# Performance work log

Measured on AMD Instinct MI355X. Metric: run time of the kernel, lower is better.

## Reference

```python
import math
import jax, jax.numpy as jnp
from jax import lax

D_MODEL = 1024
BATCH = 16
SEQ = 256
DEPTH = 2
DEC_BATCH = 4
DEC_SEQ = 2048

GRID_W = 64
N_DIR = 2
S5_WIDTH = D_MODEL // 2
S5_GROUP_CH = 16
S5_GROUPS = S5_WIDTH // S5_GROUP_CH
S5_STATE = 64
GLA_WIDTH = D_MODEL // 2
GLA_HEADS = 4
GLA_DV = GLA_WIDTH // GLA_HEADS
GLA_DK = GLA_DV // 2
GLA_KEY_WIDTH = GLA_HEADS * GLA_DK
GLA_GATE_RANK = 16
GLA_GATE_NORM = 16.0
GLA_CHUNK = 32
EPS = 1e-6
IN_WIDTHS = (S5_WIDTH, S5_WIDTH, GLA_KEY_WIDTH, GLA_KEY_WIDTH, GLA_WIDTH, GLA_WIDTH, GLA_GATE_RANK, D_MODEL, D_MODEL)
D_IN = sum(IN_WIDTHS)


def rmsnorm(x, g):
    xf = x.astype(jnp.float32)
    y = xf * lax.rsqrt(jnp.mean(xf * xf, axis=-1, keepdims=True) + EPS)
    return (y * g.astype(jnp.float32)).astype(x.dtype)


def _split_points():
    pts, acc = [], 0
    for w in IN_WIDTHS[:-1]:
        acc += w
        pts.append(acc)
    return pts


def grid_pos_embed(length, dim, dtype):
    rows = length // GRID_W
    quarter = dim // 4
    freqs = jnp.exp(-math.log(10000.0) * jnp.arange(quarter, dtype=jnp.float32) / quarter)

    def sincos(pos):
        ang = pos.astype(jnp.float32)[:, None] * freqs[None, :]
        return jnp.concatenate([jnp.sin(ang), jnp.cos(ang)], axis=-1)

    er = sincos(jnp.arange(rows))
    ec = sincos(jnp.arange(GRID_W))
    pe = jnp.concatenate([jnp.broadcast_to(er[:, None, :], (rows, GRID_W, dim // 2)),
                          jnp.broadcast_to(ec[None, :, :], (rows, GRID_W, dim // 2))], axis=-1)
    return pe.reshape(rows * GRID_W, dim).astype(dtype)


def _lin_combine(e1, e2):
    a1, b1 = e1
    a2, b2 = e2
    return a2 * a1, a2 * b1 + b2


def s5_direction(u, lam_re, lam_im, log_dt, b_c, h0):
    lam = lax.complex(lam_re.astype(jnp.float32), lam_im.astype(jnp.float32))
    dt = jnp.exp(log_dt.astype(jnp.float32))[:, None]
    a_bar = jnp.exp(lam * dt)
    b_bar = ((a_bar - 1.0) / lam)[..., None] * b_c
    bu = jnp.einsum('gpc,blgc->blgp', b_bar, u.astype(jnp.complex64))
    bu = bu.at[:, 0].add(a_bar[None] * h0)
    a = jnp.broadcast_to(a_bar, bu.shape)
    _, h = lax.associative_scan(_lin_combine, (a, bu), axis=1)
    return h


def s5_branch(u, p, h0_re, h0_im):
    bsz, length, _ = u.shape
    uf = u.astype(jnp.float32).reshape(bsz, length, S5_GROUPS, S5_GROUP_CH)
    b_c = lax.complex(p['s5_b_re'].astype(jnp.float32), p['s5_b_im'].astype(jnp.float32))
    c_c = lax.complex(p['s5_c_re'].astype(jnp.float32), p['s5_c_im'].astype(jnp.float32))
    h0 = lax.complex(h0_re.astype(jnp.float32), h0_im.astype(jnp.float32))
    h_f = s5_direction(uf, p['s5_lam_re'][0], p['s5_lam_im'][0], p['s5_log_dt'][0], b_c, h0[:, 0])
    h_b = jnp.flip(s5_direction(jnp.flip(uf, 1), p['s5_lam_re'][1], p['s5_lam_im'][1],
                                p['s5_log_dt'][1], b_c, h0[:, 1]), 1)
    y = jnp.einsum('gcp,blgp->blgc', c_c, h_f + h_b).real.reshape(bsz, length, S5_WIDTH)
    y = y + p['s5_d'].astype(jnp.float32) * uf.reshape(bsz, length, S5_WIDTH)
    y = jax.nn.gelu(y).astype(u.dtype)
    y = y * jax.nn.sigmoid(y @ p['w_glu'] + p['b_glu'])
    h_final = jnp.stack([h_f[:, -1], h_b[:, 0]], axis=1)
    return y, h_final.real, h_final.imag


def gla_chunked(q, k, v, g, s0):
    bsz, length, nh, dk = q.shape
    dv = v.shape[-1]
    n = length // GLA_CHUNK
    q = q.astype(jnp.float32).reshape(bsz, n, GLA_CHUNK, nh, dk)
    k = k.astype(jnp.float32).reshape(bsz, n, GLA_CHUNK, nh, dk)
    v = v.astype(jnp.float32).reshape(bsz, n, GLA_CHUNK, nh, dv)
    g = g.astype(jnp.float32).reshape(bsz, n, GLA_CHUNK, nh, dk)
    b = jnp.cumsum(g, axis=2)
    b_last = b[:, :, -1]
    causal = jnp.tril(jnp.ones((GLA_CHUNK, GLA_CHUNK), dtype=bool))[None, None, :, :, None, None]
    diff = b[:, :, :, None] - b[:, :, None, :]
    decay = jnp.exp(jnp.where(causal, diff, -jnp.inf))
    scores = jnp.einsum('bnihd,bnijhd,bnjhd->bnhij', q, decay, k)
    o_intra = jnp.einsum('bnhij,bnjhe->bnihe', scores, v)
    k_to_end = k * jnp.exp(b_last[:, :, None] - b)
    u_chunk = jnp.einsum('bnjhd,bnjhe->bnhde', k_to_end, v)
    a_chunk = jnp.exp(b_last)

    def step(s, inp):
        a_c, u_c = inp
        return a_c[..., None] * s + u_c, s

    s_final, s_start = lax.scan(step, s0.astype(jnp.float32),
                                (jnp.moveaxis(a_chunk, 1, 0), jnp.moveaxis(u_chunk, 1, 0)))
    s_start = jnp.moveaxis(s_start, 0, 1)
    o_inter = jnp.einsum('bnihd,bnhde->bnihe', q * jnp.exp(b), s_start)
    o = (o_intra + o_inter).reshape(bsz, length, nh, dv)
    return o, s_final


def gla_branch(q_in, k_in, v_in, g_low, p, s0):
    bsz, length, _ = q_in.shape
    q = q_in.reshape(bsz, length, GLA_HEADS, GLA_DK) * (GLA_DK ** -0.5)
    k = k_in.reshape(bsz, length, GLA_HEADS, GLA_DK)
    v = v_in.reshape(bsz, length, GLA_HEADS, GLA_DV)

    def log_decay(d):
        logits = (g_low @ p['gla_wg_up'][d] + p['gla_bg'][d]).astype(jnp.float32)
        return (jax.nn.log_sigmoid(logits) / GLA_GATE_NORM).reshape(bsz, length, GLA_HEADS, GLA_DK)

    o_f, s_f = gla_chunked(q, k, v, log_decay(0), s0[:, 0])
    o_b, s_b = gla_chunked(jnp.flip(q, 1), jnp.flip(k, 1), jnp.flip(v, 1), jnp.flip(log_decay(1), 1), s0[:, 1])
    o = o_f + jnp.flip(o_b, 1)
    o = rmsnorm(o, p['gla_norm_g'].reshape(GLA_HEADS, GLA_DV)).reshape(bsz, length, GLA_WIDTH)
    return o.astype(q_in.dtype), jnp.stack([s_f, s_b], axis=1)


def trunk_layer(x, cond, p, s5_re0, s5_im0, gla0):
    mod = jax.nn.silu(cond) @ p['w_mod'] + p['b_mod']
    shift, scale, gate = jnp.split(mod[:, None, :], 3, axis=-1)
    h = rmsnorm(x, p['norm_g']) * (1.0 + scale) + shift
    proj = h @ p['w_in']
    u_a, gate_a, q, k, v, gate_b, g_low, m_a, m_b = jnp.split(proj, _split_points(), axis=-1)
    y_a, s5_re, s5_im = s5_branch(u_a, p, s5_re0, s5_im0)
    y_a = y_a * jax.nn.silu(gate_a)
    y_b, gla_s = gla_branch(q, k, v, g_low, p, gla0)
    y_b = y_b * jax.nn.silu(gate_b)
    merged = jax.nn.sigmoid(m_a) * (y_a @ p['w_pa']) + jax.nn.sigmoid(m_b) * (y_b @ p['w_pb'])
    x = x + gate * (merged @ p['w_o'])
    return x, s5_re, s5_im, gla_s


def setup_inputs(seed: int = 0) -> dict:
    key = jax.random.key(seed)
    ks = jax.random.split(key, 32)
    nrm = lambda i, shape, s=1.0: s * jax.random.normal(ks[i], shape, jnp.float32)
    d = D_MODEL
    lam_im_base = math.pi * jnp.arange(S5_STATE, dtype=jnp.float32)
    return {
        'x_prompt': nrm(0, (BATCH, SEQ, d)),
        'x_sample': nrm(1, (DEC_BATCH, DEC_SEQ, d)),
        'c': nrm(2, (DEC_BATCH, d)),
        'state_s5_re': nrm(3, (DEC_BATCH, DEPTH, N_DIR, S5_GROUPS, S5_STATE), 0.3),
        'state_s5_im': nrm(4, (DEC_BATCH, DEPTH, N_DIR, S5_GROUPS, S5_STATE), 0.3),
        'state_gla': nrm(5, (DEC_BATCH, DEPTH, N_DIR, GLA_HEADS, GLA_DK, GLA_DV), 0.3),
        'c_ctx': nrm(6, (d,)),
        'norm_g': 1.0 + nrm(7, (DEPTH, d), 0.02),
        'w_mod': nrm(8, (DEPTH, d, 3 * d), d ** -0.5),
        'b_mod': nrm(9, (DEPTH, 3 * d), 0.02),
        'w_in': nrm(10, (DEPTH, d, D_IN), d ** -0.5),
        'gla_wg_up': nrm(11, (DEPTH, N_DIR, GLA_GATE_RANK, GLA_KEY_WIDTH), GLA_GATE_RANK ** -0.5),
        'gla_bg': nrm(12, (DEPTH, N_DIR, GLA_KEY_WIDTH), 0.1),
        'gla_norm_g': 1.0 + nrm(13, (DEPTH, GLA_WIDTH), 0.02),
        's5_lam_re': -0.5 + nrm(14, (DEPTH, N_DIR, S5_GROUPS, S5_STATE), 0.01),
        's5_lam_im': lam_im_base + nrm(15, (DEPTH, N_DIR, S5_GROUPS, S5_STATE), 0.01),
        's5_log_dt': jax.random.uniform(ks[16], (DEPTH, N_DIR, S5_GROUPS), jnp.float32,
                                        math.log(1e-3), math.log(1e-1)),
        's5_b_re': nrm(17, (DEPTH, S5_GROUPS, S5_STATE, S5_GROUP_CH), (2 * S5_GROUP_CH) ** -0.5),
        's5_b_im': nrm(18, (DEPTH, S5_GROUPS, S5_STATE, S5_GROUP_CH), (2 * S5_GROUP_CH) ** -0.5),
        's5_c_re': nrm(19, (DEPTH, S5_GROUPS, S5_GROUP_CH, S5_STATE), S5_STATE ** -0.5),
        's5_c_im': nrm(20, (DEPTH, S5_GROUPS, S5_GROUP_CH, S5_STATE), S5_STATE ** -0.5),
        's5_d': nrm(21, (DEPTH, S5_WIDTH)),
        'w_glu': nrm(22, (DEPTH, S5_WIDTH, S5_WIDTH), S5_WIDTH ** -0.5),
        'b_glu': nrm(23, (DEPTH, S5_WIDTH), 0.02),
        'w_pa': nrm(24, (DEPTH, S5_WIDTH, d), S5_WIDTH ** -0.5),
        'w_pb': nrm(25, (DEPTH, GLA_WIDTH, d), GLA_WIDTH ** -0.5),
        'w_o': nrm(26, (DEPTH, d, d), d ** -0.5),
        'final_norm_g': 1.0 + nrm(27, (d,), 0.02),
    }


def reference(x_prompt, x_sample, c, state_s5_re, state_s5_im, state_gla, c_ctx, norm_g, w_mod, b_mod,
              w_in, gla_wg_up, gla_bg, gla_norm_g, s5_lam_re, s5_lam_im, s5_log_dt, s5_b_re, s5_b_im,
              s5_c_re, s5_c_im, s5_d, w_glu, b_glu, w_pa, w_pb, w_o, final_norm_g):
    bp = x_prompt.shape[0]
    xp = x_prompt
    xs = x_sample + grid_pos_embed(x_sample.shape[1], D_MODEL, x_sample.dtype)[None]
    zero_s5 = jnp.zeros((bp, N_DIR, S5_GROUPS, S5_STATE), jnp.float32)
    zero_gla = jnp.zeros((bp, N_DIR, GLA_HEADS, GLA_DK, GLA_DV), jnp.float32)
    cond_ctx = c_ctx[None]
    new_re, new_im, new_gla = [], [], []
    for l in range(DEPTH):
        p = {'norm_g': norm_g[l], 'w_mod': w_mod[l], 'b_mod': b_mod[l], 'w_in': w_in[l],
             'gla_wg_up': gla_wg_up[l], 'gla_bg': gla_bg[l], 'gla_norm_g': gla_norm_g[l],
             's5_lam_re': s5_lam_re[l], 's5_lam_im': s5_lam_im[l], 's5_log_dt': s5_log_dt[l],
             's5_b_re': s5_b_re[l], 's5_b_im': s5_b_im[l], 's5_c_re': s5_c_re[l], 's5_c_im': s5_c_im[l],
             's5_d': s5_d[l], 'w_glu': w_glu[l], 'b_glu': b_glu[l], 'w_pa': w_pa[l], 'w_pb': w_pb[l],
             'w_o': w_o[l]}
        xp, re_l, im_l, gla_l = trunk_layer(xp, cond_ctx, p, zero_s5, zero_s5, zero_gla)
        new_re.append(re_l)
        new_im.append(im_l)
        new_gla.append(gla_l)
        xs, _, _, _ = trunk_layer(xs, c, p, state_s5_re[:, l], state_s5_im[:, l], state_gla[:, l])
    y_prompt = rmsnorm(xp, final_norm_g)
    y_sample = rmsnorm(xs, final_norm_g)
    new_s5_re = jnp.stack(new_re, axis=1).astype(x_prompt.dtype)
    new_s5_im = jnp.stack(new_im, axis=1).astype(x_prompt.dtype)
    new_gla_state = jnp.stack(new_gla, axis=1).astype(x_prompt.dtype)
    return (y_prompt, y_sample, new_s5_re, new_s5_im, new_gla_state)
```

## Files before the change

kernel.hip:

```cpp
#include <hip/hip_runtime.h>
#include <hip/hip_cooperative_groups.h>
#include <stdint.h>
#include <math.h>
#include <stdio.h>
namespace cg = cooperative_groups;

#ifndef REP_PREP
#define REP_PREP 0
#endif
#ifndef REP_GIN
#define REP_GIN 0
#endif
#ifndef REP_X1
#define REP_X1 0
#endif
#ifndef REP_X2
#define REP_X2 0
#endif
#ifndef REP_Y
#define REP_Y 0
#endif
#ifndef REP_MERGE
#define REP_MERGE 0
#endif
// ... 148 lines not shown
    int r = idx >> 9, i = idx & 511;
    int pos = r < 32 ? r : r - 32;
    int q = i & 255;
    double f = exp(-log(10000.0) * (double)q / 256.0);
    double ang = (double)pos * f;
    float v = (float)((i < 256) ? sin(ang) : cos(ang));
    if (r < 32) p.pos_r[r * 512 + i] = v; else p.pos_c[(r - 32) * 512 + i] = v;
  }
  for (int it = VBID; it < 3584; it += NVB) {
    int l = it / 1792, r = it % 1792;
    if (r < 1216) {
      transpose_tile(p.w_in + (size_t)l * 1024 * DIN, 1024, DIN, p.w_inT + (size_t)l * DINP * LDH, r % 16, r / 16, sm, LDH);
    } else if (r < 1280) {
      r -= 1216;
      transpose_tile(p.w_glu + (size_t)l * 512 * 512, 512, 512, p.w_gluT + (size_t)l * 512 * 512, r % 8, r / 8, sm);
    } else if (r < 1408) {
      r -= 1280;
      transpose_tile(p.w_pa + (size_t)l * 512 * 1024, 512, 1024, p.w_paT + (size_t)l * 1024 * 512, r % 8, r / 8, sm);
    } else if (r < 1536) {
      r -= 1408;
      transpose_tile(p.w_pb + (size_t)l * 512 * 1024, 512, 1024, p.w_pbT + (size_t)l * 1024 * 512, r % 8, r / 8, sm);
    } else {
      r -= 1536;
      transpose_tile(p.w_o + (size_t)l * 1024 * 1024, 1024, 1024, p.w_oT + (size_t)l * 1024 * 1024, r % 16, r / 16, sm);
    }
  }
}

DI void phase_h(const Params& p, int l) {
  const int tid = tid_(), lane = tid & 63, w = tid >> 6;
  for (int it = VBID; it < NTOK / 4; it += NVB) {
    const int tok = it * 4 + w;
    float4 v[4];
    float* xs = p.out + (size_t)tok * D;
    if (l == 0) {
      const float* src = tok < NPROMPT ? p.x_prompt + (size_t)tok * D : p.x_sample + (size_t)(tok - NPROMPT) * D;
#pragma unroll
      for (int i = 0; i < 4; ++i) v[i] = *(const float4*)(src + lane * 4 + 256 * i);
      if (tok >= NPROMPT) {
        int t = (tok - NPROMPT) & 2047, row = t >> 6, col = t & 63;
#pragma unroll
        for (int i = 0; i < 4; ++i) {
          int d = lane * 4 + 256 * i;
          const float* pe = d < 512 ? p.pos_r + row * 512 + d : p.pos_c + col * 512 + (d - 512);
          float4 e = *(const float4*)pe;
          v[i].x += e.x; v[i].y += e.y; v[i].z += e.z; v[i].w += e.w;
        }
      }
#pragma unroll
      for (int i = 0; i < 4; ++i) *(float4*)(xs + lane * 4 + 256 * i) = v[i];
    } else {
#pragma unroll
      for (int i = 0; i < 4; ++i) v[i] = *(const float4*)(xs + lane * 4 + 256 * i);
    }
    float ss = 0.f;
#pragma unroll
    for (int i = 0; i < 4; ++i) ss += v[i].x * v[i].x + v[i].y * v[i].y + v[i].z * v[i].z + v[i].w * v[i].w;
    ss = wave_sum(ss);
    const float rstd = rsqrtf(ss * (1.f / 1024.f) + EPS);
    const float* md = p.mod + (size_t)(l * 5 + cond_of_tok(tok)) * 3072;
    const float* ng = p.norm_g + l * 1024;
#pragma unroll
    for (int i = 0; i < 4; ++i) {
      int d = lane * 4 + 256 * i;
      float4 g = *(const float4*)(ng + d);
      float4 sh = *(const float4*)(md + d);
      float4 sc = *(const float4*)(md + 1024 + d);
      {
        const float4 sh1 = *(const float4*)(md + MODH + d);
        const float4 sc1 = *(const float4*)(md + MODH + 1024 + d);
        sh.x += sh1.x; sh.y += sh1.y; sh.z += sh1.z; sh.w += sh1.w;
        sc.x += sc1.x; sc.y += sc1.y; sc.z += sc1.z; sc.w += sc1.w;
      }
      float a0 = v[i].x * rstd * g.x * (1.f + sc.x) + sh.x;
      float a1 = v[i].y * rstd * g.y * (1.f + sc.y) + sh.y;
      float a2 = v[i].z * rstd * g.z * (1.f + sc.z) + sh.z;
      float a3 = v[i].w * rstd * g.w * (1.f + sc.w) + sh.w;
      uint2 o; o.x = pack2(a0, a1); o.y = pack2(a2, a3);
      *(uint2*)(p.h + (size_t)tok * LDH + d) = o;
    }
  }
}

DI void gemm_core(const bfu* __restrict__ A, int lda, const bfu* __restrict__ B, int ldb, int K, char* smem,
                  f32x16 (&acc)[2][2]) {
  const int tid = tid_(), lane = tid & 63, w = tid >> 6, wm = w >> 1, wn = w & 1;
  const int c8 = tid & 7, r0 = tid >> 3;
  const bfu* ga = A + (size_t)r0 * lda + c8 * 8;
  const bfu* gb = B + (size_t)r0 * ldb + c8 * 8;
  const int st_off = r0 * 128 + ((c8 ^ ((r0 >> 1) & 7)) * 16);
  const int fr = lane & 31, hh = lane >> 5, fsw = (fr >> 1) & 7;
  const int a_base = (wm * 64 + fr) * 128;
  const int b_base = 16384 + (wn * 64 + fr) * 128;
  uint4 ra0, ra1, ra2, ra3, rb0, rb1, rb2, rb3, qa0, qa1, qa2, qa3, qb0, qb1, qb2, qb3;
  const int KT = K >> 6;
#define GEMM_LOADT(RA, RB, tile)                                                           \
  {                                                                                        \
    const int t_ = (tile) < KT ? (tile) : KT - 1;                                          \
    const bfu* ga_ = ga + t_ * 64; const bfu* gb_ = gb + t_ * 64;                          \
    RA##0 = *(const uint4*)(ga_);                        RB##0 = *(const uint4*)(gb_);                        \
    RA##1 = *(const uint4*)(ga_ + (size_t)32 * lda);     RB##1 = *(const uint4*)(gb_ + (size_t)32 * ldb);     \
    RA##2 = *(const uint4*)(ga_ + (size_t)64 * lda);     RB##2 = *(const uint4*)(gb_ + (size_t)64 * ldb);     \
    RA##3 = *(const uint4*)(ga_ + (size_t)96 * lda);     RB##3 = *(const uint4*)(gb_ + (size_t)96 * ldb);     \
  }
#define GEMM_STORET(buf, RA, RB)                                                           \
  {                                                                                        \
    *(uint4*)((buf) + st_off) = RA##0;          *(uint4*)((buf) + 16384 + st_off) = RB##0;          \
    *(uint4*)((buf) + st_off + 4096) = RA##1;   *(uint4*)((buf) + 16384 + st_off + 4096) = RB##1;   \
    *(uint4*)((buf) + st_off + 8192) = RA##2;   *(uint4*)((buf) + 16384 + st_off + 8192) = RB##2;   \
    *(uint4*)((buf) + st_off + 12288) = RA##3;  *(uint4*)((buf) + 16384 + st_off + 12288) = RB##3;  \
  }
#define GEMM_COMPUTE(cur)                                                                  \
  _Pragma("unroll") for (int s = 0; s < 4; ++s) {                                          \
    const int co = ((2 * s + hh) ^ fsw) * 16;                                              \
    bf16x8 a0 = *(const bf16x8*)((cur) + a_base + co);                                     \
    bf16x8 a1 = *(const bf16x8*)((cur) + a_base + 4096 + co);                              \
    bf16x8 b0 = *(const bf16x8*)((cur) + b_base + co);                                     \
    bf16x8 b1 = *(const bf16x8*)((cur) + b_base + 4096 + co);                              \
    acc[0][0] = __builtin_amdgcn_mfma_f32_32x32x16_bf16(a0, b0, acc[0][0], 0, 0, 0);       \
    acc[0][1] = __builtin_amdgcn_mfma_f32_32x32x16_bf16(a0, b1, acc[0][1], 0, 0, 0);       \
    acc[1][0] = __builtin_amdgcn_mfma_f32_32x32x16_bf16(a1, b0, acc[1][0], 0, 0, 0);       \
    acc[1][1] = __builtin_amdgcn_mfma_f32_32x32x16_bf16(a1, b1, acc[1][1], 0, 0, 0);       \
  }
  GEMM_LOADT(ra, rb, 0)
  GEMM_LOADT(qa, qb, 1)
  GEMM_STORET(smem, ra, rb)
  __syncthreads();
#pragma unroll 1
  for (int kt = 0; kt < KT; kt += 2) {
    GEMM_LOADT(ra, rb, kt + 2)
    __builtin_amdgcn_sched_barrier(0);
    GEMM_COMPUTE(smem)
    __builtin_amdgcn_sched_barrier(0);
    GEMM_STORET(smem + 32768, qa, qb)
    __syncthreads();
    GEMM_LOADT(qa, qb, kt + 3)
    __builtin_amdgcn_sched_barrier(0);
    GEMM_COMPUTE(smem + 32768)
    __builtin_amdgcn_sched_barrier(0);
    GEMM_STORET(smem, ra, rb)
    __syncthreads();
  }
}

DI void acc_zero(f32x16 (&acc)[2][2]) {
#pragma unroll
  for (int i = 0; i < 2; ++i)
#pragma unroll
    for (int j = 0; j < 2; ++j)
#pragma unroll
      for (int r = 0; r < 16; ++r) acc[i][j][r] = 0.f;
}

DI void acc_to_lds(const f32x16 (&acc)[2][2], char* smem) {
  float* sf = (float*)smem;
  const int tid = tid_(), lane = tid & 63, w = tid >> 6;
  const int rb = (w >> 1) * 64 + 4 * (lane >> 5), cb = (w & 1) * 64 + (lane & 31);
#pragma unroll
  for (int i = 0; i < 2; ++i)
#pragma unroll
    for (int j = 0; j < 2; ++j)
#pragma unroll
      for (int r = 0; r < 16; ++r)
        sf[(rb + i * 32 + (r & 3) + 8 * (r >> 2)) * 128 + cb + j * 32] = acc[i][j][r];
}
#define EPI_LDS(...)                                                             \
  {                                                                              \
    acc_to_lds(acc, smem);                                                       \
    __syncthreads();                                                             \
    _Pragma("unroll 1") for (int it_ = 0; it_ < 8; ++it_) {                      \
      const int row = (tid_() >> 4) + 16 * it_;                             \
      const int c0 = (tid_() & 15) * 8;                                     \
      float v[8];                                                                \
      {                                                                          \
        const float4 t0 = *(const float4*)(smem + (row * 128 + c0) * 4);         \
        const float4 t1 = *(const float4*)(smem + (row * 128 + c0 + 4) * 4);     \
        v[0] = t0.x; v[1] = t0.y; v[2] = t0.z; v[3] = t0.w;                      \
        v[4] = t1.x; v[5] = t1.y; v[6] = t1.z; v[7] = t1.w;                      \
      }                                                                          \
      __VA_ARGS__                                                                \
    }                                                                            \
    __syncthreads();                                                             \
  }

typedef __attribute__((ext_vector_type(4))) float f32x4;
constexpr int G_BK = 64, G_HALF = 128, G_HT = G_HALF * G_BK;
// ... 208 lines not shown
    for (int q = 0; q < 4; ++q) {
      const int t = 4 * r + q;
      const int nK = t;
      const int nE = d == 0 ? 31 - t : t;
      const int nG = d == 0 ? t + 1 : 32 - t;
      float m, s_, c_;
      m = expf(lr * dt * (float)nK); sincosf(li * dt * (float)nK, &s_, &c_);
      sAK[((d * 4 + q) * 64 + pp) * 2] = m * c_; sAK[((d * 4 + q) * 64 + pp) * 2 + 1] = m * s_;
      m = expf(lr * dt * (float)nE); sincosf(li * dt * (float)nE, &s_, &c_);
      sAE[((d * 4 + q) * 64 + pp) * 2] = m * c_; sAE[((d * 4 + q) * 64 + pp) * 2 + 1] = m * s_;
      m = expf(lr * dt * (float)nG); sincosf(li * dt * (float)nG, &s_, &c_);
      sAG[((d * 4 + q) * 64 + pp) * 2] = m * c_; sAG[((d * 4 + q) * 64 + pp) * 2 + 1] = m * s_;
    }
  } else {
    for (int idx = tid - 128; idx < 1024; idx += 128) {
      sCr[idx] = p.c_re[(size_t)(l * 32 + g) * 1024 + idx];
      sCi[idx] = p.c_im[(size_t)(l * 32 + g) * 1024 + idx];
    }
  }
  __syncthreads();
  for (int idx = tid; idx < 256 * 64; idx += 256) {
    const int row = idx >> 6, cc = idx & 63, q = cc >> 4, c = cc & 15;
    const int part = row >> 6, pp = row & 63, d = part >> 1;
    const float ar = sAE[((d * 4 + q) * 64 + pp) * 2], ai = sAE[((d * 4 + q) * 64 + pp) * 2 + 1];
    const float br = sBr[(d * 64 + pp) * 16 + c], bi = sBi[(d * 64 + pp) * 16 + c];
    const float v = (part & 1) ? (ar * bi + ai * br) : (ar * br - ai * bi);
    E[(size_t)row * 512 + (4 * r + q) * 16 + c] = f2bf(v);
  }
  for (int idx = tid; idx < 64 * 256; idx += 256) {
    const int rr = idx >> 8, col = idx & 255, q = rr >> 4, c = rr & 15;
    const int part = col >> 6, pp = col & 63, d = part >> 1;
    const float ar = sAG[((d * 4 + q) * 64 + pp) * 2], ai = sAG[((d * 4 + q) * 64 + pp) * 2 + 1];
    const float cr = sCr[c * 64 + pp], ci = sCi[c * 64 + pp];
    const float v = (part & 1) ? -(cr * ai + ci * ar) : (cr * ar - ci * ai);
    MG[(size_t)((4 * r + q) * 16 + c) * 768 + 512 + col] = f2bf(v);
  }
  {
    const int d = tid >> 7, q = (tid >> 5) & 3, c = (tid >> 1) & 15, ch = tid & 1;
    float acc[8];
#pragma unroll
    for (int e = 0; e < 8; ++e) acc[e] = 0.f;
    for (int pp = 0; pp < 64; ++pp) {
      const float ar = sAK[((d * 4 + q) * 64 + pp) * 2], ai = sAK[((d * 4 + q) * 64 + pp) * 2 + 1];
      const float cr = sCr[c * 64 + pp], ci = sCi[c * 64 + pp];
      const float wr = cr * ar - ci * ai, wi = cr * ai + ci * ar;
#pragma unroll
      for (int e = 0; e < 8; ++e)
        acc[e] += wr * sBr[(d * 64 + pp) * 16 + ch * 8 + e] - wi * sBi[(d * 64 + pp) * 16 + ch * 8 + e];
    }
#pragma unroll
    for (int e = 0; e < 8; ++e) sK[((d * 4 + q) * 16 + c) * 16 + ch * 8 + e] = acc[e];
  }
  __syncthreads();
  for (int idx = tid; idx < 8192; idx += 256) {
    const int ch = idx & 1, c = (idx >> 1) & 15, tp = (idx >> 5) & 31, q = (idx >> 10) & 3, d = idx >> 12;
    const int tau = 4 * r + q;
    int sp;
    bool valid;
    if (d == 0) { sp = tp - tau; valid = sp >= 0; } else { sp = tp + tau; valid = (sp <= 31) && (tau > 0); }
    if (valid) {
      float v[8];
#pragma unroll
      for (int e = 0; e < 8; ++e) {
        float x = sK[((d * 4 + q) * 16 + c) * 16 + ch * 8 + e];
        if (tau == 0) x += sK[((1 * 4 + q) * 16 + c) * 16 + ch * 8 + e];
        v[e] = x;
      }
      *(uint4*)(MG + (size_t)(tp * 16 + c) * 768 + sp * 16 + ch * 8) = pack8(v);
    }
  }
  __syncthreads();
}

DI void phase_s5_gen(const Params& p, int l, char* smem) {
  for (int it = NVB - 1 - VBID; it < 256; it += NVB) s5_gen_item(p, l, it, smem);
}

DI void phase_s5_e(const Params& p, char* smem) {
  for (int q = VJ; q < 24; q += VNLOC) {
    const int g = VXCD * 4 + q / 6, r6 = q % 6, mt = r6 >> 1, nt = r6 & 1;
    f32x16 acc[2][2];
    acc_zero(acc);
    gemm_core(p.ug + ((size_t)g * NCHUNK + mt * 128) * 512, 512, p.opE + ((size_t)g * 256 + nt * 128) * 512, 512, 512,
              smem, acc);
    EPI_LDS({
      float* dst = p.ebuf + ((size_t)g * NCHUNK + mt * 128 + row) * 256 + nt * 128 + c0;
      *(float4*)dst = make_float4(v[0], v[1], v[2], v[3]);
      *(float4*)(dst + 4) = make_float4(v[4], v[5], v[6], v[7]);
    })
  }
}

DI void phase_s5_scan(const Params& p, int l) {
  const int tid = tid_();
  for (int it = VBID; it < 320; it += NVB) {
    const int wi = it * 2 + (tid >> 7);
    const int dir = (tid >> 6) & 1, pp = tid & 63;
    int chunk0, n, b, g;
    bool prompt;
    if (wi < 128) { b = wi >> 5; g = wi & 31; chunk0 = (NPROMPT + b * 2048) >> 5; n = 64; prompt = false; }
    else { int q = wi - 128; b = q >> 5; g = q & 31; chunk0 = (b * 256) >> 5; n = 8; prompt = true; }
    const size_t pi = ((size_t)(l * 2 + dir) * 32 + g) * 64 + pp;
    const float lr = p.lam_re[pi], li = p.lam_im[pi];
    const float dt = expf(p.log_dt[(l * 2 + dir) * 32 + g]);
    const float mag = expf(lr * dt * 32.f);
    float sn, cs;
    sincosf(li * dt * 32.f, &sn, &cs);
    const float are = mag * cs, aim = mag * sn;
    float hre = 0.f, him = 0.f;
    if (!prompt) {
      size_t si = ((size_t)((b * 2 + l) * 2 + dir)) * 2048 + g * 64 + pp;
      hre = p.st_re[si]; him = p.st_im[si];
    }
    const float* eb = p.ebuf + ((size_t)g * NCHUNK + chunk0) * 256 + dir * 128 + pp;
    bfu* cb = p.carry + ((size_t)g * NCHUNK + chunk0) * 256 + dir * 128 + pp;
    for (int k0 = 0; k0 < n; k0 += 8) {
      float er[8], ei[8];
#pragma unroll
      for (int j = 0; j < 8; ++j) {
        const int k = dir == 0 ? k0 + j : n - 1 - (k0 + j);
        er[j] = eb[(size_t)k * 256];
        ei[j] = eb[(size_t)k * 256 + 64];
      }
#pragma unroll
      for (int j = 0; j < 8; ++j) {
        const int k = dir == 0 ? k0 + j : n - 1 - (k0 + j);
        cb[(size_t)k * 256] = f2bf(hre);
        cb[(size_t)k * 256 + 64] = f2bf(him);
        const float nre = are * hre - aim * him + er[j];
        const float nim = are * him + aim * hre + ei[j];
        hre = nre; him = nim;
      }
    }
    if (prompt) {
      size_t oi = ((size_t)((b * 2 + l) * 2 + dir)) * 2048 + g * 64 + pp;
      p.out[OUT_RE + oi] = hre;
      p.out[OUT_IM + oi] = him;
    }
  }
}

DI void phase_s5_y(const Params& p, int l, char* smem) {
  for (int q = VJ; q < 48; q += VNLOC) {
    const int g = VXCD * 4 + q / 12, r12 = q % 12, mt = r12 >> 2, nt = r12 & 3;
    f32x16 acc[2][2];
    acc_zero(acc);
    const bfu* Bm = p.opMG + ((size_t)g * 512 + nt * 128) * 768;
    gemm_core(p.ug + ((size_t)g * NCHUNK + mt * 128) * 512, 512, Bm, 768, 512, smem, acc);
    gemm_core(p.carry + ((size_t)g * NCHUNK + mt * 128) * 256, 256, Bm + 512, 768, 256, smem, acc);
    EPI_LDS({
      const int chunk = mt * 128 + row, nn = nt * 128 + c0, tp = nn >> 4, c = nn & 15;
      const int tok = chunk * 32 + tp;
      float u[8], o[8];
      unpack8(*(const uint4*)(p.ug + ((size_t)g * NTOK + tok) * 16 + c), u);
      const float* dsk = p.s5_d + l * 512 + g * 16 + c;
      _Pragma("unroll") for (int e = 0; e < 8; ++e) o[e] = geluf_(v[e] + dsk[e] * u[e]);
      *(uint4*)(p.ys5 + (size_t)tok * 512 + g * 16 + c) = pack8(o);
    })
  }
}

DI void phase_glu(const Params& p, int l, char* smem) {
  const bfu* W = p.w_gluT + (size_t)l * 512 * 512;
  for (int iter = 0;; ++iter) {
    int mt, nt;
    if (!xcd_tile<96, 4, 12>(iter, mt, nt)) break;
    f32x16 acc[2][2];
    acc_zero(acc);
    gemm_core(p.ys5 + (size_t)mt * 128 * 512, 512, W + (size_t)nt * 128 * 512, 512, 512, smem, acc);
    const int m0 = mt * 128, n0 = nt * 128;
    EPI_LDS({
      const int n = n0 + c0;
      const size_t tk = (size_t)(m0 + row);
      float y[8], ga[8], o[8];
      unpack8(*(const uint4*)(p.ys5 + tk * 512 + n), y);
      unpack8(*(const uint4*)(p.proj + tk * PW + OFF_GA + n), ga);
      const float* bg = p.b_glu + l * 512 + n;
      _Pragma("unroll") for (int e = 0; e < 8; ++e) o[e] = y[e] * sigmoidf_(v[e] + bg[e]) * siluf_(ga[e]);
      *(uint4*)(p.ya + tk * 512 + n) = pack8(o);
    })
  }
}

constexpr int GL_QS = 0;
constexpr int GL_KS = GL_QS + 32 * 144;
constexpr int GL_KHT = GL_KS + 32 * 144;
constexpr int GL_VT = GL_KHT + 64 * 80;
constexpr int GL_PS = GL_VT + 128 * 80;
constexpr int GL_ST = GL_PS + 32 * 80;
constexpr int GL_AV = GL_ST + 128 * 144;
constexpr int GL_TOT = GL_AV + 256;
constexpr int GL_OS = GL_TOT + 1024;
static_assert(GL_OS + 32 * 132 * 4 <= 65536, "gla lds");

DI void gla_segment_info(int seg, int& tok_base, bool& prompt, int& b, int& sidx) {
  if (seg < 16) { prompt = true; b = seg; sidx = 0; tok_base = seg * 256; }
  else { int q = seg - 16; prompt = false; b = q >> 3; sidx = q & 7; tok_base = NPROMPT + b * 2048 + sidx * 256; }
}

template <bool STATE_ONLY>
DI void gla_chain(const Params& p, int l, char* smem, int seg, int hd, int dir) {
  const int tid = tid_(), lane = tid & 63, w = tid >> 6;
  const int fr = lane & 31, hh = lane >> 5;
  int tok_base, b, sidx;
  bool prompt;
  gla_segment_info(seg, tok_base, prompt, b, sidx);
  const int dk = tid & 63, tq = tid >> 6;
  const int dvl = tid & 127, th = tid >> 7;
  const int jw = w & 1, thw = w >> 1, dkm = 32 * jw + fr;
  bf16x8 wgB;
  {
    unsigned wp[4];
#pragma unroll
    for (int e = 0; e < 4; ++e) {
      const float w0 = p.wg_up[((size_t)(l * 2 + dir) * 16 + 8 * hh + 2 * e) * 256 + hd * 64 + dkm];
      const float w1 = p.wg_up[((size_t)(l * 2 + dir) * 16 + 8 * hh + 2 * e + 1) * 256 + hd * 64 + dkm];
      wp[e] = pack2(w0, w1);
    }
    wgB = __builtin_bit_cast(bf16x8, make_uint4(wp[0], wp[1], wp[2], wp[3]));
  }
  const float bgv = p.bg[(l * 2 + dir) * 256 + hd * 64 + dkm];
  float* sAv = (float*)(smem + GL_AV);
  float* sTot = (float*)(smem + GL_TOT);
  float* sOs = (float*)(smem + GL_OS);

  f32x16 S[2];
  {
    const int dvc = 32 * w + fr;
    if (STATE_ONLY || prompt) {
#pragma unroll
      for (int mt = 0; mt < 2; ++mt)
#pragma unroll
        for (int r = 0; r < 16; ++r) S[mt][r] = 0.f;
    } else {
      const float* sp = p.st_gla + ((size_t)(((b * 2 + l) * 2 + dir) * 4 + hd)) * 8192;
#pragma unroll
      for (int mt = 0; mt < 2; ++mt)
#pragma unroll
        for (int r = 0; r < 16; ++r) S[mt][r] = sp[(32 * mt + (r & 3) + 8 * (r >> 2) + 4 * hh) * 128 + dvc];
      const int nprev = dir == 0 ? sidx : 7 - sidx;
      if (nprev > 0) {
        f32x16 cs[2], ns[2];
        float4 ca[8], na[8];
#define GLA_SEG_LOAD(SS, AA, qq)                                                                       \
        {                                                                                              \
          const int sprev_ = dir == 0 ? (qq) : 7 - (qq);                                               \
          const size_t ci_ = (size_t)(((b * 8 + sprev_) * 4 + hd) * 2 + dir);                          \
          const float* sl_ = p.gla_sloc + ci_ * 8192 + dvc;                                            \
          const float* al_ = p.gla_aseg + ci_ * 64 + 4 * hh;                                           \
          _Pragma("unroll") for (int mt = 0; mt < 2; ++mt)                                             \
          _Pragma("unroll") for (int r = 0; r < 16; ++r)                                               \
            SS[mt][r] = sl_[(32 * mt + (r & 3) + 8 * (r >> 2) + 4 * hh) * 128];                        \
// ... 166 lines not shown
#pragma unroll
        for (int s4 = 0; s4 < 4; ++s4) {
          bf16x8 a = *(const bf16x8*)(smem + GL_QS + fr * 144 + (16 * s4 + 8 * hh) * 2);
          bf16x8 sb = *(const bf16x8*)(smem + GL_ST + dvc * 144 + (16 * s4 + 8 * hh) * 2);
          o = __builtin_amdgcn_mfma_f32_32x32x16_bf16(a, sb, o, 0, 0, 0);
        }
      }
#pragma unroll
      for (int mt = 0; mt < 2; ++mt) {
        f32x16 U;
#pragma unroll
        for (int r = 0; r < 16; ++r) U[r] = 0.f;
        bf16x8 ka0 = *(const bf16x8*)(smem + GL_KHT + (32 * mt + fr) * 80 + (8 * hh) * 2);
        bf16x8 ka1 = *(const bf16x8*)(smem + GL_KHT + (32 * mt + fr) * 80 + (16 + 8 * hh) * 2);
        U = __builtin_amdgcn_mfma_f32_32x32x16_bf16(ka0, vb0, U, 0, 0, 0);
        U = __builtin_amdgcn_mfma_f32_32x32x16_bf16(ka1, vb1, U, 0, 0, 0);
#pragma unroll
        for (int q = 0; q < 4; ++q) {
          const float4 av = *(const float4*)(sAv + 32 * mt + 8 * q + 4 * hh);
          S[mt][4 * q + 0] = av.x * S[mt][4 * q + 0] + U[4 * q + 0];
          S[mt][4 * q + 1] = av.y * S[mt][4 * q + 1] + U[4 * q + 1];
          S[mt][4 * q + 2] = av.z * S[mt][4 * q + 2] + U[4 * q + 2];
          S[mt][4 * q + 3] = av.w * S[mt][4 * q + 3] + U[4 * q + 3];
          if (!STATE_ONLY) {
            uint2 pk;
            pk.x = pack2(S[mt][4 * q], S[mt][4 * q + 1]);
            pk.y = pack2(S[mt][4 * q + 2], S[mt][4 * q + 3]);
            *(uint2*)(smem + GL_ST + dvc * 144 + (32 * mt + 8 * q + 4 * hh) * 2) = pk;
          }
        }
      }
      if (!STATE_ONLY) {
#pragma unroll
        for (int r = 0; r < 16; ++r) sOs[((r & 3) + 8 * (r >> 2) + 4 * hh) * 132 + dvc] = o[r];
      }
    }
    __syncthreads();
    if (!STATE_ONLY) {
      const int t = tid >> 3, part = tid & 7;
      const int tau = dir == 0 ? t : 31 - t;
      const size_t tok = (size_t)(ctok0 + t);
      float ov[16];
#pragma unroll
      for (int q = 0; q < 4; ++q) {
        const float4 x = *(const float4*)(sOs + tau * 132 + part * 16 + 4 * q);
        ov[4 * q] = x.x; ov[4 * q + 1] = x.y; ov[4 * q + 2] = x.z; ov[4 * q + 3] = x.w;
      }
      bfu* op = p.gla_o + ((size_t)dir * NTOK + tok) * 512 + hd * 128 + part * 16;
      *(uint4*)op = pack8(*(float(*)[8])&ov[0]);
      *(uint4*)(op + 8) = pack8(*(float(*)[8])&ov[8]);
    }
  }
  const int dvc = 32 * w + fr;
  if (STATE_ONLY) {
    const size_t ci = (size_t)(((b * 8 + sidx) * 4 + hd) * 2 + dir);
    float* sl = p.gla_sloc + ci * 8192;
#pragma unroll
    for (int mt = 0; mt < 2; ++mt)
#pragma unroll
      for (int r = 0; r < 16; ++r) sl[(32 * mt + (r & 3) + 8 * (r >> 2) + 4 * hh) * 128 + dvc] = S[mt][r];
    if (thw == 0 && hh == 0) p.gla_aseg[ci * 64 + dkm] = __expf(bsum);
  } else if (prompt) {
    float* op = p.out + OUT_GLA + ((size_t)(((b * 2 + l) * 2 + dir) * 4 + hd)) * 8192;
#pragma unroll
    for (int mt = 0; mt < 2; ++mt)
#pragma unroll
      for (int r = 0; r < 16; ++r) op[(32 * mt + (r & 3) + 8 * (r >> 2) + 4 * hh) * 128 + dvc] = S[mt][r];
  }
  __syncthreads();
}

DI void phase_gla_pass1(const Params& p, int l, char* smem) {
  for (int it = NVB - 1 - VBID; it < 256; it += NVB) {
    const int dir = it & 1, hd = (it >> 1) & 3, seg = 16 + (it >> 3);
    gla_chain<true>(p, l, smem, seg, hd, dir);
  }
}
DI void phase_gla_main(const Params& p, int l, char* smem) {
  for (int it = NVB - 1 - VBID; it < 384; it += NVB) {
    const int dir = it & 1, hd = (it >> 1) & 3, seg = it >> 3;
    gla_chain<false>(p, l, smem, seg, hd, dir);
  }
}
DI void phase_gla_norm(const Params& p, int l) {
  const int tid = tid_(), lane = tid & 63, w = tid >> 6;
  for (int it = VBID; it < NTOK / 4; it += NVB) {
    const int tok = it * 4 + w;
    float a[8], b[8], gt[8], res[8];
    unpack8(*(const uint4*)(p.gla_o + (size_t)tok * 512 + lane * 8), a);
    unpack8(*(const uint4*)(p.gla_o + ((size_t)NTOK + tok) * 512 + lane * 8), b);
    unpack8(*(const uint4*)(p.proj + (size_t)tok * PW + OFF_GB + lane * 8), gt);
    float ss = 0.f;
#pragma unroll
    for (int e = 0; e < 8; ++e) { a[e] += b[e]; ss += a[e] * a[e]; }
    ss += __shfl_xor(ss, 1); ss += __shfl_xor(ss, 2); ss += __shfl_xor(ss, 4); ss += __shfl_xor(ss, 8);
    const float rs = rsqrtf(ss * (1.f / 128.f) + EPS);
    const float* g = p.gla_norm_g + l * 512 + lane * 8;
#pragma unroll
    for (int e = 0; e < 8; ++e) res[e] = a[e] * rs * g[e] * siluf_(gt[e]);
    *(uint4*)(p.yb + (size_t)tok * 512 + lane * 8) = pack8(res);
  }
}

DI void phase_merge(const Params& p, int l, char* smem) {
  const bfu* WA = p.w_paT + (size_t)l * 1024 * 512;
  const bfu* WB = p.w_pbT + (size_t)l * 1024 * 512;
  for (int iter = 0;; ++iter) {
    int mt, nt;
    if (!tile256(iter, 4, mt, nt)) break;
    const int m0 = mt * 256, n0 = nt * 256;
    f32x4 acc[2][2][4][2];
    acc256_zero(acc);
    gemm256(p.ya, 512, WA, 512, 512, m0, n0, (bfu*)smem, acc);
    uint4 pg[8], pq[8];
#define MERGE_PRE1 pg[it_] = *(const uint4*)(p.proj + (size_t)(m0 + row) * PW + OFF_MA + n0 + c0);
#define MERGE_PRE2 pg[it_] = *(const uint4*)(p.proj + (size_t)(m0 + row) * PW + OFF_MB + n0 + c0); \
                   pq[it_] = *(const uint4*)(p.merged + (size_t)(m0 + row) * D + n0 + c0);
    EPI256P(MERGE_PRE1, {
      float ma[8], o[8];
      unpack8(pg[it_], ma);
      _Pragma("unroll") for (int e = 0; e < 8; ++e) o[e] = sigmoidf_(ma[e]) * v[e];
      *(uint4*)(p.merged + (size_t)(m0 + row) * D + n0 + c0) = pack8(o);
    })
    acc256_zero(acc);
    gemm256(p.yb, 512, WB, 512, 512, m0, n0, (bfu*)smem, acc);
    EPI256P(MERGE_PRE2, {
      float mb[8], o[8], pr[8];
      unpack8(pg[it_], mb);
      uint4* mp = (uint4*)(p.merged + (size_t)(m0 + row) * D + n0 + c0);
      unpack8(pq[it_], pr);
      _Pragma("unroll") for (int e = 0; e < 8; ++e) o[e] = pr[e] + sigmoidf_(mb[e]) * v[e];
      *mp = pack8(o);
    })
  }
}

DI void phase_out(const Params& p, int l, char* smem) {
  const bfu* W = p.w_oT + (size_t)l * 1024 * 1024;
  for (int iter = 0;; ++iter) {
    int mt, nt;
    if (!tile256(iter, 4, mt, nt)) break;
    const int m0 = mt * 256, n0 = nt * 256;
    f32x4 acc[2][2][4][2];
    acc256_zero(acc);
    gemm256(p.merged, D, W, 1024, 1024, m0, n0, (bfu*)smem, acc);
    const float* gate = p.mod + (size_t)(l * 5 + cond_of_tok(m0)) * 3072 + 2048;
    float4 px0[8], px1[8];
#define OUT_PRE px0[it_] = *(const float4*)(p.out + (size_t)(m0 + row) * D + n0 + c0); \
                px1[it_] = *(const float4*)(p.out + (size_t)(m0 + row) * D + n0 + c0 + 4);
    EPI256P(OUT_PRE, {
      float* xp = p.out + (size_t)(m0 + row) * D + n0 + c0;
      const float* gp = gate + n0 + c0;
      float4 x0 = px0[it_], x1 = px1[it_];
      float4 g0 = *(const float4*)gp, g1 = *(const float4*)(gp + 4);
      {
        const float4 h0 = *(const float4*)(gp + MODH), h1 = *(const float4*)(gp + MODH + 4);
        g0.x += h0.x; g0.y += h0.y; g0.z += h0.z; g0.w += h0.w;
        g1.x += h1.x; g1.y += h1.y; g1.z += h1.z; g1.w += h1.w;
      }
      x0.x += g0.x * v[0]; x0.y += g0.y * v[1]; x0.z += g0.z * v[2]; x0.w += g0.w * v[3];
      x1.x += g1.x * v[4]; x1.y += g1.y * v[5]; x1.z += g1.z * v[6]; x1.w += g1.w * v[7];
      *(float4*)xp = x0; *(float4*)(xp + 4) = x1;
    })
  }
}

DI void phase_final(const Params& p) {
  const int tid = tid_(), lane = tid & 63, w = tid >> 6;
  for (int it = VBID; it < NTOK / 4; it += NVB) {
// ... 28 lines not shown
#define LAS __attribute__((address_space(3)))
DI unsigned xb_ld(unsigned* p) { return __hip_atomic_load(p, __ATOMIC_RELAXED, __HIP_MEMORY_SCOPE_AGENT); }
DI unsigned xb_add(unsigned* p, unsigned v) { return __hip_atomic_fetch_add(p, v, __ATOMIC_RELAXED, __HIP_MEMORY_SCOPE_AGENT); }
DI unsigned xb_xcc_id() { return (unsigned)__builtin_amdgcn_s_getreg((3 << 11) | 20) & 0xFu; }
#define XB_SPIN(cond, bar) do { unsigned _sp = 0; while (cond) { __builtin_amdgcn_s_sleep(1); \
    if ((++_sp & 255u) == 0u) { if (xb_ld(&(bar)[XB_TMO])) break; if (_sp > XB_SPIN_CAP) { atomicAdd(&(bar)[XB_TMO], 1u); break; } } } } while (0)
struct XcdBarrier { unsigned* bar; unsigned x; volatile LAS unsigned* st; };
DI XcdBarrier xcd_barrier_post(unsigned* bar, volatile LAS unsigned* st) {
  XcdBarrier b; b.bar = bar; b.x = xb_xcc_id(); b.st = st;
  if (threadIdx.x == 0) (void)xb_add(&bar[XB_XCNT(b.x)], 1u);
  return b;
}
DI void xcd_barrier_complete(unsigned* bar, unsigned x, unsigned& nloc, unsigned& nx) {
  const unsigned G = gridDim.x * gridDim.y * gridDim.z;
  unsigned sum, cnt, mine, sp = 0u;
  for (;;) {
    sum = 0u; cnt = 0u; mine = 0u;
#pragma unroll
    for (unsigned j = 0; j < 16; ++j) { const unsigned c = xb_ld(&bar[XB_XCNT(j)]); sum += c; cnt += (c > 0u) ? 1u : 0u; mine = (j == x) ? c : mine; }
    if (sum == G) break;
    __builtin_amdgcn_s_sleep(1);
    if ((++sp & 255u) == 0u) { if (xb_ld(&bar[XB_TMO])) break; if (sp > XB_SPIN_CAP) { atomicAdd(&bar[XB_TMO], 1u); break; } }
  }
  nloc = mine > 0u ? mine : 1u; nx = cnt > 0u ? cnt : 1u;
}
DI void xcd_barrier(const XcdBarrier& b) {
  asm volatile("s_waitcnt vmcnt(0)" ::: "memory");
  __syncthreads();
  if (threadIdx.x == 0) {
    unsigned* bar = b.bar;
    __builtin_amdgcn_s_waitcnt(0);
    unsigned nloc = b.st[0], nx = b.st[1];
    if (nloc == 0u) { xcd_barrier_complete(bar, b.x, nloc, nx); b.st[0] = nloc; b.st[1] = nx; }
    const unsigned old = xb_add(&bar[XB_XSUB(b.x)], 1u);
    const unsigned gen = old / nloc;
    if (old + 1u == (gen + 1u) * nloc) {
      __builtin_amdgcn_fence(__ATOMIC_RELEASE, "agent");
      asm volatile("s_waitcnt vmcnt(0)" ::: "memory");
      const unsigned og = xb_add(&bar[XB_TOP], 1u);
      const unsigned tg = og / nx;
      if (og + 1u == (tg + 1u) * nx) xb_add(&bar[XB_TOPGEN], 1u);
      else XB_SPIN(xb_ld(&bar[XB_TOPGEN]) == tg, bar);
      __builtin_amdgcn_fence(__ATOMIC_ACQUIRE, "agent");
      xb_add(&bar[XB_XGEN(b.x)], 1u);
      asm volatile("s_waitcnt vmcnt(0)" ::: "memory");
    } else {
      XB_SPIN(xb_ld(&bar[XB_XGEN(b.x)]) == gen, bar);
      __builtin_amdgcn_fence(__ATOMIC_ACQUIRE, "agent");
      asm volatile("s_waitcnt vmcnt(0)" ::: "memory");
    }
  }
  __syncthreads();
}

#ifndef REP_SYNC
#define REP_SYNC 0
#endif
__global__ void __launch_bounds__(512, 2) k_mega(Params p) {
  extern __shared__ __attribute__((aligned(16))) char smem_all[];
  cg::grid_group grid = cg::this_grid();
  char* smem = smem_all;
#define smh (smem_all + VHALF * 65536)
  volatile LAS unsigned* xst = (volatile LAS unsigned*)(smem_all + 131072);
  if (threadIdx.x < 4) xst[threadIdx.x] = 0u;
  __syncthreads();
  XcdBarrier xb = xcd_barrier_post(p.bar, xst);
#define GSYNC() xcd_barrier(xb)
  phase_prep(p, smh);
  phase_s5_gen(p, 0, smh);
  GSYNC();
  if (p.bar == nullptr) grid.sync();
  for (int l = 0; l < 2; ++l) {
    phase_h(p, l);
    GSYNC();
    phase_gemm_in(p, l, smem);
    GSYNC();
    phase_s5_e(p, smh);
    phase_gla_pass1(p, l, smh);
    GSYNC();
    phase_s5_scan(p, l);
    phase_gla_main(p, l, smh);
    GSYNC();
    phase_s5_y(p, l, smh);
    phase_gla_norm(p, l);
    GSYNC();
    phase_glu(p, l, smh);
    GSYNC();
    phase_merge(p, l, smem);
    if (l == 0 && (blockIdx.x >> 3) >= 24) {
      const int hb = (int)((((blockIdx.x >> 3) - 24) * 8 + (blockIdx.x & 7)) * 2) + VHALF;
      s5_gen_item(p, 1, hb, smh);
    }
    GSYNC();
    phase_out(p, l, smem);
    if (l == 0 && (blockIdx.x >> 3) >= 24) {
      const int hb = (int)((((blockIdx.x >> 3) - 24) * 8 + (blockIdx.x & 7)) * 2) + VHALF;
      s5_gen_item(p, 1, hb + 128, smh);
    }
    GSYNC();
    for (int rep = 0; rep < REP_SYNC; ++rep) GSYNC();
  }
  phase_final(p);
}

extern "C" void kernel_launch(void* const* d_in, const int* in_sizes, int n_in, void* d_out, int out_size,
                              void* d_ws, size_t ws_size, hipStream_t stream) {
  Params p{};
  const float* const* in = (const float* const*)d_in;
  p.x_prompt = in[0]; p.x_sample = in[1]; p.c = in[2]; p.st_re = in[3]; p.st_im = in[4]; p.st_gla = in[5];
  p.c_ctx = in[6]; p.norm_g = in[7]; p.w_mod = in[8]; p.b_mod = in[9]; p.w_in = in[10]; p.wg_up = in[11];
  p.bg = in[12]; p.gla_norm_g = in[13]; p.lam_re = in[14]; p.lam_im = in[15]; p.log_dt = in[16];
  p.b_re = in[17]; p.b_im = in[18]; p.c_re = in[19]; p.c_im = in[20]; p.s5_d = in[21]; p.w_glu = in[22];
  p.b_glu = in[23]; p.w_pa = in[24]; p.w_pb = in[25]; p.w_o = in[26]; p.final_g = in[27];
  p.out = (float*)d_out;
  char* ws = (char*)d_ws;
  size_t off = 0;
  auto take = [&](size_t bytes) { char* r = ws + off; off += (bytes + 255) & ~(size_t)255; return r; };
  p.w_inT = (bfu*)take((size_t)2 * DINP * LDH * 2);
  p.w_gluT = (bfu*)take((size_t)2 * 512 * 512 * 2);
  p.w_paT = (bfu*)take((size_t)2 * 1024 * 512 * 2);
  p.w_pbT = (bfu*)take((size_t)2 * 1024 * 512 * 2);
  p.w_oT = (bfu*)take((size_t)2 * 1024 * 1024 * 2);
  p.pos_r = (float*)take((size_t)32 * 512 * 4);
  p.pos_c = (float*)take((size_t)64 * 512 * 4);
  p.h = (bfu*)take((size_t)NTOK * LDH * 2);
  p.proj = (bfu*)take((size_t)NTOK * PW * 2);
  p.ys5 = (bfu*)take((size_t)NTOK * 512 * 2);
  p.ya = (bfu*)take((size_t)NTOK * 512 * 2);
  p.yb = (bfu*)take((size_t)NTOK * 512 * 2);
  p.merged = (bfu*)take((size_t)NTOK * D * 2);
  p.tmp_s5 = nullptr;
  p.ebuf = (float*)p.merged;
  p.carry = (bfu*)((char*)p.merged + (size_t)32 * NCHUNK * 256 * 4);
  p.ug = (bfu*)take((size_t)32 * NTOK * 16 * 2);
  p.opMG = (bfu*)take((size_t)32 * 512 * 768 * 2);
  p.opE = (bfu*)take((size_t)32 * 256 * 512 * 2);
  p.gla_sloc = (float*)p.ys5;
  p.gla_aseg = (float*)((char*)p.ys5 + (size_t)256 * 8192 * 4);
  if (off > ws_size) fprintf(stderr, "workspace too small: %zu > %zu\n", off, ws_size);
  p.bar = (unsigned*)take((size_t)XCD_BAR_WORDS * 4);
  p.mod = (float*)take((size_t)2 * 2 * 5 * 3072 * 4);
  p.gla_o = (bfu*)p.h;
  p.tmp_gla = (float*)p.h;
  constexpr size_t kLds = 131072 + 16;
  static int grid_blocks = 0;
  if (!grid_blocks) {
    int dev = 0, cus = 0, per_cu = 0;
    hipGetDevice(&dev);
    hipDeviceGetAttribute(&cus, hipDeviceAttributeMultiprocessorCount, dev);
    hipFuncSetAttribute((const void*)k_mega, hipFuncAttributeMaxDynamicSharedMemorySize, (int)kLds);
    hipOccupancyMaxActiveBlocksPerMultiprocessor(&per_cu, k_mega, 512, kLds);
    if (per_cu > 1) per_cu = 1;
    grid_blocks = cus * per_cu;
    if (grid_blocks % 8 != 0 || grid_blocks <= 0) fprintf(stderr, "unexpected grid %d\n", grid_blocks);
  }
  hipMemsetAsync(p.bar, 0, (size_t)XCD_BAR_WORDS * 4, stream);
  void* args[] = {&p};
  hipError_t e = hipLaunchCooperativeKernel((void*)k_mega, dim3(grid_blocks), dim3(512), args, kLds, stream);
  if (e != hipSuccess) fprintf(stderr, "cooperative launch failed: %s (grid %d)\n", hipGetErrorString(e), grid_blocks);
}
```

Measured before the change: 964.0 us.

## Fuse S5 two-part GEMM into one K loop and split GLA norm across phases

```diff
diff --git a/kernel.hip b/kernel.hip
--- a/kernel.hip
+++ b/kernel.hip
@@ -254,8 +254,8 @@
   }
 }
 
-DI void gemm_core(const bfu* __restrict__ A, int lda, const bfu* __restrict__ B, int ldb, int K, char* smem,
-                  f32x16 (&acc)[2][2]) {
+DI void gemm_core(const bfu* A, int lda, const bfu* __restrict__ B, int ldb, int K, char* smem,
+                  f32x16 (&acc)[2][2], const bfu* A2, int lda2, int K2) {
   const int tid = tid_(), lane = tid & 63, w = tid >> 6, wm = w >> 1, wn = w & 1;
   const int c8 = tid & 7, r0 = tid >> 3;
   const bfu* ga = A + (size_t)r0 * lda + c8 * 8;
@@ -265,15 +265,19 @@
   const int a_base = (wm * 64 + fr) * 128;
   const int b_base = 16384 + (wn * 64 + fr) * 128;
   uint4 ra0, ra1, ra2, ra3, rb0, rb1, rb2, rb3, qa0, qa1, qa2, qa3, qb0, qb1, qb2, qb3;
-  const int KT = K >> 6;
+  const int KT1 = K >> 6, KT = (K + K2) >> 6;
+  const bfu* ga2 = A2 + (size_t)r0 * lda2 + c8 * 8;
 #define GEMM_LOADT(RA, RB, tile)                                                           \
   {                                                                                        \
     const int t_ = (tile) < KT ? (tile) : KT - 1;                                          \
-    const bfu* ga_ = ga + t_ * 64; const bfu* gb_ = gb + t_ * 64;                          \
-    RA##0 = *(const uint4*)(ga_);                        RB##0 = *(const uint4*)(gb_);                        \
-    RA##1 = *(const uint4*)(ga_ + (size_t)32 * lda);     RB##1 = *(const uint4*)(gb_ + (size_t)32 * ldb);     \
-    RA##2 = *(const uint4*)(ga_ + (size_t)64 * lda);     RB##2 = *(const uint4*)(gb_ + (size_t)64 * ldb);     \
-    RA##3 = *(const uint4*)(ga_ + (size_t)96 * lda);     RB##3 = *(const uint4*)(gb_ + (size_t)96 * ldb);     \
+    const bool s2_ = t_ >= KT1;                                                            \
+    const bfu* ga_ = s2_ ? ga2 + (t_ - KT1) * 64 : ga + t_ * 64;                           \
+    const size_t la_ = s2_ ? (size_t)lda2 : (size_t)lda;                                   \
+    const bfu* gb_ = gb + t_ * 64;                                                         \
+    RA##0 = *(const uint4*)(ga_);                 RB##0 = *(const uint4*)(gb_);                        \
+    RA##1 = *(const uint4*)(ga_ + 32 * la_);      RB##1 = *(const uint4*)(gb_ + (size_t)32 * ldb);     \
+    RA##2 = *(const uint4*)(ga_ + 64 * la_);      RB##2 = *(const uint4*)(gb_ + (size_t)64 * ldb);     \
+    RA##3 = *(const uint4*)(ga_ + 96 * la_);      RB##3 = *(const uint4*)(gb_ + (size_t)96 * ldb);     \
   }
 #define GEMM_STORET(buf, RA, RB)                                                           \
   {                                                                                        \
@@ -648,7 +652,7 @@
     f32x16 acc[2][2];
     acc_zero(acc);
     gemm_core(p.ug + ((size_t)g * NCHUNK + mt * 128) * 512, 512, p.opE + ((size_t)g * 256 + nt * 128) * 512, 512, 512,
-              smem, acc);
+              smem, acc, p.ug, 512, 0);
     EPI_LDS({
       float* dst = p.ebuf + ((size_t)g * NCHUNK + mt * 128 + row) * 256 + nt * 128 + c0;
       *(float4*)dst = make_float4(v[0], v[1], v[2], v[3]);
@@ -712,8 +716,8 @@
     f32x16 acc[2][2];
     acc_zero(acc);
     const bfu* Bm = p.opMG + ((size_t)g * 512 + nt * 128) * 768;
-    gemm_core(p.ug + ((size_t)g * NCHUNK + mt * 128) * 512, 512, Bm, 768, 512, smem, acc);
-    gemm_core(p.carry + ((size_t)g * NCHUNK + mt * 128) * 256, 256, Bm + 512, 768, 256, smem, acc);
+    gemm_core(p.ug + ((size_t)g * NCHUNK + mt * 128) * 512, 512, Bm, 768, 512, smem, acc,
+              p.carry + ((size_t)g * NCHUNK + mt * 128) * 256, 256, 256);
     EPI_LDS({
       const int chunk = mt * 128 + row, nn = nt * 128 + c0, tp = nn >> 4, c = nn & 15;
       const int tok = chunk * 32 + tp;
@@ -733,7 +737,7 @@
     if (!xcd_tile<96, 4, 12>(iter, mt, nt)) break;
     f32x16 acc[2][2];
     acc_zero(acc);
-    gemm_core(p.ys5 + (size_t)mt * 128 * 512, 512, W + (size_t)nt * 128 * 512, 512, 512, smem, acc);
+    gemm_core(p.ys5 + (size_t)mt * 128 * 512, 512, W + (size_t)nt * 128 * 512, 512, 512, smem, acc, p.ys5, 512, 0);
     const int m0 = mt * 128, n0 = nt * 128;
     EPI_LDS({
       const int n = n0 + c0;
@@ -1066,9 +1070,10 @@
     gla_chain<false>(p, l, smem, seg, hd, dir);
   }
 }
-DI void phase_gla_norm(const Params& p, int l) {
+DI void phase_gla_norm(const Params& p, int l, int part) {
   const int tid = tid_(), lane = tid & 63, w = tid >> 6;
-  for (int it = VBID; it < NTOK / 4; it += NVB) {
+  const int ib = (VJ - 48) * 8 + VXCD;
+  for (int it = part * (NTOK / 8) + (VJ >= 48 ? ib : NTOK); it < (part + 1) * (NTOK / 8); it += 128) {
     const int tok = it * 4 + w;
     float a[8], b[8], gt[8], res[8];
     unpack8(*(const uint4*)(p.gla_o + (size_t)tok * 512 + lane * 8), a);
@@ -1263,9 +1268,10 @@
     phase_gla_main(p, l, smh);
     GSYNC();
     phase_s5_y(p, l, smh);
-    phase_gla_norm(p, l);
+    phase_gla_norm(p, l, 0);
     GSYNC();
     phase_glu(p, l, smh);
+    phase_gla_norm(p, l, 1);
     GSYNC();
     phase_merge(p, l, smem);
     if (l == 0 && (blockIdx.x >> 3) >= 24) {
```

Measured after the change: 947.4 us. No clear change (-1.7%).
